# Kernel tuning notes

Measured on AMD Instinct MI355X. Metric: run time of the kernel, lower is better.

## Reference

```python
"""Two layers of a hybrid parallel-branch backbone for a flow-matching generator over latent tokens.

Inputs:
  x      (BATCH, SEQ, D_MODEL)    noisy latent tokens (flattened grid, row = t // GRID_W, col = t % GRID_W)
  c      (BATCH, D_MODEL)         per-sample conditioning vector (timestep + pooled condition)
  ctx    (BATCH, CTX_LEN, D_MODEL) context tokens, an un-noised prefix processed by the same layers
  c_ctx  (D_MODEL,)               learned constant conditioning vector for context tokens
  per-layer weights stacked over DEPTH.
Output:
  (BATCH, SEQ, D_MODEL) latent stream after DEPTH layers.

Each layer: sandwich RMSNorm with adaLN shift/scale/gate, one combined input projection feeding two
parallel token mixers (windowed GQA with sink logits, differential attention), each widened with a SiLU
gate path, projected to D_MODEL, merged by per-channel sigmoid gates, then one output projection.
"""
import math
import jax, jax.numpy as jnp
from jax import lax
import numpy as np

D_MODEL = 2048
BATCH = 2
SEQ = 8192
DEPTH = 2

GRID_W = 64
CTX_LEN = 256
HEAD_DIM = 128
A_Q_HEADS = D_MODEL // HEAD_DIM
A_KV_HEADS = A_Q_HEADS // 4
A_GROUP = A_Q_HEADS // A_KV_HEADS
WINDOW = 128
BLOCK = 128
B_QK_DIM = HEAD_DIM
B_V_DIM = 2 * B_QK_DIM
B_HEADS = D_MODEL // B_V_DIM
A_WIDTH = A_Q_HEADS * HEAD_DIM
A_KV_WIDTH = A_KV_HEADS * HEAD_DIM
B_QK_WIDTH = B_HEADS * 2 * B_QK_DIM
B_WIDTH = B_HEADS * B_V_DIM
KV_SPLITS = (A_KV_WIDTH, A_KV_WIDTH, B_QK_WIDTH, B_WIDTH)
Q_SPLITS = (A_WIDTH, A_WIDTH, B_QK_WIDTH, B_WIDTH, D_MODEL, D_MODEL)
KV_COLS = sum(KV_SPLITS)
Q_COLS = sum(Q_SPLITS)
IN_COLS = KV_COLS + Q_COLS
ROPE_THETA = 10000.0
EPS = 1e-6
NEG = -1e30
ADA_STD = 0.5


def rmsnorm(x, g):
    xf = x.astype(jnp.float32)
    y = xf * lax.rsqrt(jnp.mean(xf * xf, axis=-1, keepdims=True) + EPS)
    return (y * g.astype(jnp.float32)).astype(x.dtype)


def split_cols(p, sizes):
    idx = np.cumsum(sizes)[:-1].tolist()
    return jnp.split(p, idx, axis=-1)


def axial_rope_tables(n_lat):
    rows = n_lat // GRID_W
    r = jnp.repeat(jnp.arange(rows, dtype=jnp.float32), GRID_W)
    col = jnp.tile(jnp.arange(GRID_W, dtype=jnp.float32), rows)
    n_freq = HEAD_DIM // 4
    inv = ROPE_THETA ** (-jnp.arange(n_freq, dtype=jnp.float32) / n_freq)
    ang = jnp.concatenate([r[:, None] * inv, col[:, None] * inv], axis=-1)
    return jnp.cos(ang), jnp.sin(ang)


def apply_rope(x, cos, sin):
    half = x.shape[-1] // 2
    x1, x2 = x[..., :half], x[..., half:]
    c = cos[None, :, None, :].astype(x.dtype)
    s = sin[None, :, None, :].astype(x.dtype)
    return jnp.concatenate([x1 * c - x2 * s, x2 * c + x1 * s], axis=-1)


def adaln(cvec, w, b):
    m = jax.nn.silu(cvec) @ w + b
    return jnp.split(m, 3, axis=-1)


def window_gqa_latent(q, k, v, k_ctx, v_ctx, sink):
    B, S = q.shape[0], q.shape[1]
    C = k_ctx.shape[1]
    nb = S // BLOCK
    scale = HEAD_DIM ** -0.5
    qb = q.reshape(B, nb, BLOCK, A_KV_HEADS, A_GROUP, HEAD_DIM) * scale
    pad = ((0, 0), (BLOCK, BLOCK), (0, 0), (0, 0))
    kb = jnp.pad(k, pad).reshape(B, nb + 2, BLOCK, A_KV_HEADS, HEAD_DIM)
    vb = jnp.pad(v, pad).reshape(B, nb + 2, BLOCK, A_KV_HEADS, HEAD_DIM)
    kw = jnp.concatenate([kb[:, :-2], kb[:, 1:-1], kb[:, 2:]], axis=2)
    vw = jnp.concatenate([vb[:, :-2], vb[:, 1:-1], vb[:, 2:]], axis=2)
    s_loc = jnp.einsum('bnqhgd,bnkhd->bnhgqk', qb, kw).astype(jnp.float32)
    blk = jnp.arange(nb)[:, None, None]
    qpos = blk * BLOCK + jnp.arange(BLOCK)[None, :, None]
    kpos = (blk - 1) * BLOCK + jnp.arange(3 * BLOCK)[None, None, :]
    valid = (kpos >= 0) & (kpos < S) & (jnp.abs(qpos - kpos) <= WINDOW)
    s_loc = jnp.where(valid[None, :, None, None], s_loc, NEG)
    s_ctx = jnp.einsum('bnqhgd,bchd->bnhgqc', qb, k_ctx).astype(jnp.float32)
    s_sink = jnp.broadcast_to(sink.astype(jnp.float32).reshape(1, 1, A_KV_HEADS, A_GROUP, 1, 1),
                              s_ctx.shape[:-1] + (1,))
    p = jax.nn.softmax(jnp.concatenate([s_loc, s_ctx, s_sink], axis=-1), axis=-1)
    p_loc = p[..., :3 * BLOCK].astype(v.dtype)
    p_ctx = p[..., 3 * BLOCK:3 * BLOCK + C].astype(v.dtype)
    o = (jnp.einsum('bnhgqk,bnkhd->bnqhgd', p_loc, vw)
         + jnp.einsum('bnhgqc,bchd->bnqhgd', p_ctx, v_ctx))
    return o.reshape(B, S, A_WIDTH)


def window_gqa_context(q, k, v, sink):
    B, C = q.shape[0], q.shape[1]
    qg = q.reshape(B, C, A_KV_HEADS, A_GROUP, HEAD_DIM) * (HEAD_DIM ** -0.5)
    s = jnp.einsum('bqhgd,bkhd->bhgqk', qg, k).astype(jnp.float32)
    s_sink = jnp.broadcast_to(sink.astype(jnp.float32).reshape(1, A_KV_HEADS, A_GROUP, 1, 1),
                              s.shape[:-1] + (1,))
    p = jax.nn.softmax(jnp.concatenate([s, s_sink], axis=-1), axis=-1)[..., :C].astype(v.dtype)
    o = jnp.einsum('bhgqk,bkhd->bqhgd', p, v)
    return o.reshape(B, C, A_WIDTH)


def diff_attn_latent(q, k_all, v_all, lam):
    B, S = q.shape[0], q.shape[1]
    nb = S // BLOCK
    qb = jnp.moveaxis(q.reshape(B, nb, BLOCK, B_HEADS, 2, B_QK_DIM) * (B_QK_DIM ** -0.5), 1, 0)

    def one_block(qblk):
        s = jnp.einsum('bqhmd,bkhmd->bhmqk', qblk, k_all).astype(jnp.float32)
        p = jax.nn.softmax(s, axis=-1)
        pd = (p[:, :, 0] - lam * p[:, :, 1]).astype(v_all.dtype)
        return jnp.einsum('bhqk,bkhe->bqhe', pd, v_all)

    o = lax.map(one_block, qb)
    return jnp.moveaxis(o, 0, 1).reshape(B, S, B_HEADS, B_V_DIM)


def diff_attn_context(q, k, v, lam):
    s = jnp.einsum('bqhmd,bkhmd->bhmqk', q * (B_QK_DIM ** -0.5), k).astype(jnp.float32)
    p = jax.nn.softmax(s, axis=-1)
    pd = (p[:, :, 0] - lam * p[:, :, 1]).astype(v.dtype)
    return jnp.einsum('bhqk,bkhe->bqhe', pd, v)


def diff_output(o, g_sub, lam_init):
    B, L = o.shape[0], o.shape[1]
    return (rmsnorm(o, g_sub) * (1.0 - lam_init)).reshape(B, L, B_WIDTH)


def branch_merge(o_a, z_a, o_b, z_b, g_a, g_b, wpa, wpb, wo):
    y_a = (o_a * jax.nn.silu(z_a)) @ wpa
    y_b = (o_b * jax.nn.silu(z_b)) @ wpb
    return (jax.nn.sigmoid(g_a) * y_a + jax.nn.sigmoid(g_b) * y_b) @ wo


def setup_inputs(seed: int = 0) -> dict:
    key = jax.random.key(seed)
    ks = jax.random.split(key, 16)
    f32 = jnp.float32
    D = D_MODEL
    nrm = lambda k, shape, s: jax.random.normal(k, shape, f32) * s
    return {
        "x": nrm(ks[0], (BATCH, SEQ, D), 1.0),
        "c": nrm(ks[1], (BATCH, D), 1.0),
        "ctx": nrm(ks[2], (BATCH, CTX_LEN, D), 1.0),
        "c_ctx": nrm(ks[3], (D,), 1.0),
        "w_ada": nrm(ks[4], (DEPTH, D, 3 * D), ADA_STD * D ** -0.5),
        "b_ada": nrm(ks[5], (DEPTH, 3 * D), 0.01),
        "g_pre": 1.0 + nrm(ks[6], (DEPTH, D), 0.02),
        "g_post": 1.0 + nrm(ks[7], (DEPTH, D), 0.02),
        "w_in": nrm(ks[8], (DEPTH, D, IN_COLS), D ** -0.5),
        "sink": nrm(ks[9], (DEPTH, A_Q_HEADS), 1.0),
        "lam_qk": nrm(ks[10], (DEPTH, 4, B_QK_DIM), 0.1),
        "g_subln": 1.0 + nrm(ks[11], (DEPTH, B_V_DIM), 0.02),
        "w_proj_a": nrm(ks[12], (DEPTH, A_WIDTH, D), A_WIDTH ** -0.5),
        "w_proj_b": nrm(ks[13], (DEPTH, B_WIDTH, D), B_WIDTH ** -0.5),
        "w_out": nrm(ks[14], (DEPTH, D, D), D ** -0.5),
    }


def reference(x, c, ctx, c_ctx, w_ada, b_ada, g_pre, g_post, w_in, sink, lam_qk, g_subln,
              w_proj_a, w_proj_b, w_out):
    B, S = x.shape[0], x.shape[1]
    C = ctx.shape[1]
    cos, sin = axial_rope_tables(S)
    for l in range(DEPTH):
        last = l == DEPTH - 1
        lam_init = 0.8 - 0.6 * math.exp(-0.3 * l)
        lq1, lk1, lq2, lk2 = [t.astype(jnp.float32) for t in lam_qk[l]]
        lam = jnp.exp(jnp.sum(lq1 * lk1)) - jnp.exp(jnp.sum(lq2 * lk2)) + lam_init

        sh_x, sc_x, gt_x = adaln(c, w_ada[l], b_ada[l])
        sh_c, sc_c, gt_c = adaln(c_ctx, w_ada[l], b_ada[l])
        hx = rmsnorm(x, g_pre[l]) * (1.0 + sc_x[:, None]) + sh_x[:, None]
        hc = rmsnorm(ctx, g_pre[l]) * (1.0 + sc_c) + sh_c

        px = hx @ w_in[l]
        k_a, v_a, k_b, v_b = split_cols(px[..., :KV_COLS], KV_SPLITS)
        q_a, z_a, q_b, z_b, g_a, g_b = split_cols(px[..., KV_COLS:], Q_SPLITS)
        q_a = apply_rope(q_a.reshape(B, S, A_Q_HEADS, HEAD_DIM), cos, sin)
        k_a = apply_rope(k_a.reshape(B, S, A_KV_HEADS, HEAD_DIM), cos, sin)
        v_a = v_a.reshape(B, S, A_KV_HEADS, HEAD_DIM)
        q_b = apply_rope(q_b.reshape(B, S, 2 * B_HEADS, B_QK_DIM), cos, sin).reshape(B, S, B_HEADS, 2, B_QK_DIM)
        k_b = apply_rope(k_b.reshape(B, S, 2 * B_HEADS, B_QK_DIM), cos, sin).reshape(B, S, B_HEADS, 2, B_QK_DIM)
        v_b = v_b.reshape(B, S, B_HEADS, B_V_DIM)

        pc_kv = hc @ w_in[l][:, :KV_COLS]
        kc_a, vc_a, kc_b, vc_b = split_cols(pc_kv, KV_SPLITS)
        kc_a = kc_a.reshape(B, C, A_KV_HEADS, HEAD_DIM)
        vc_a = vc_a.reshape(B, C, A_KV_HEADS, HEAD_DIM)
        kc_b = kc_b.reshape(B, C, B_HEADS, 2, B_QK_DIM)
        vc_b = vc_b.reshape(B, C, B_HEADS, B_V_DIM)

        o_a = window_gqa_latent(q_a, k_a, v_a, kc_a, vc_a, sink[l])
        k_all = jnp.concatenate([kc_b, k_b], axis=1)
        v_all = jnp.concatenate([vc_b, v_b], axis=1)
        o_b = diff_output(diff_attn_latent(q_b, k_all, v_all, lam), g_subln[l], lam_init)
        out_x = branch_merge(o_a, z_a, o_b, z_b, g_a, g_b, w_proj_a[l], w_proj_b[l], w_out[l])

        if not last:
            pc_q = hc @ w_in[l][:, KV_COLS:]
            qc_a, zc_a, qc_b, zc_b, gc_a, gc_b = split_cols(pc_q, Q_SPLITS)
            oc_a = window_gqa_context(qc_a.reshape(B, C, A_Q_HEADS, HEAD_DIM), kc_a, vc_a, sink[l])
            oc_b = diff_output(diff_attn_context(qc_b.reshape(B, C, B_HEADS, 2, B_QK_DIM), kc_b, vc_b, lam),
                               g_subln[l], lam_init)
            out_c = branch_merge(oc_a, zc_a, oc_b, zc_b, gc_a, gc_b, w_proj_a[l], w_proj_b[l], w_out[l])
            ctx = ctx + gt_c * rmsnorm(out_c, g_post[l])

        x = x + gt_x[:, None] * rmsnorm(out_x, g_post[l])
    return x
```

## Files before the change

### kernel.hip

```cpp
#include <hip/hip_runtime.h>
#include <hip/hip_bf16.h>
#include <hip/hip_cooperative_groups.h>
#include <cstdio>
#include <cstdint>
#include <cmath>
namespace cg = cooperative_groups;

constexpr int DM = 2048, NB = 2, SEQ = 8192, DEPTH = 2, CTX = 256;
constexpr int RPB = CTX + SEQ;
constexpr int MROWS = NB * RPB;
constexpr int INC = 17408;
constexpr int C_KA = 0, C_VA = 512, C_KB = 1024, C_VB = 3072, C_QA = 5120, C_ZA = 7168, C_QB = 9216, C_ZB = 11264, C_GA = 13312, C_GB = 15360;
constexpr float EPS = 1e-6f;

namespace pg8 {
#define PG8_LAS __attribute__((address_space(3)))
typedef unsigned short bf16_t;
typedef short bf16x8 __attribute__((ext_vector_type(8)));
typedef float f32x4 __attribute__((ext_vector_type(4)));
typedef unsigned u32x4 __attribute__((ext_vector_type(4)));
constexpr int BM = 256, BK = 64, HALF = 128, HTB = HALF * BK * 2  , STAGE_BYTES = 8 * HTB, NXCD = 8, WGM = 8;

__host__ __device__ __forceinline__ int lds_byte(int r, int c) { const int st = (r >> 4) * 2 + (c >> 5), rr = r & 15, cc = c & 31, ob = rr * 64 + cc * 2; return st * 1024 + (ob ^ (((ob >> 9) & 1) << 5)); }
__host__ __device__ __forceinline__ void stage_rc(int b, int& R, int& C) { const int st = b / 1024, sb = b % 1024, swz = sb ^ (((sb >> 9) & 1) << 5); R = (st >> 1) * 16 + swz / 64; C = (st & 1) * 32 + (swz % 64) / 2; }
// ... 640 lines not shown
    if ((++_sp & 255u) == 0u) { if (xb_ld(&(bar)[XB_TMO])) break; if (_sp > XB_SPIN_CAP) { atomicAdd(&(bar)[XB_TMO], 1u); break; } } } } while (0)

struct XcdBarrier {
    unsigned* bar; unsigned x;
    volatile LAS unsigned* st;
};

__device__ __forceinline__ XcdBarrier xcd_barrier_post(unsigned* bar, volatile LAS unsigned* st) {
    XcdBarrier b; b.bar = bar; b.x = xb_xcc_id(); b.st = st;
    if (threadIdx.x == 0) (void)xb_add(&bar[XB_XCNT(b.x)], 1u);
    return b;
}
__device__ __forceinline__ void xcd_barrier_complete(unsigned* bar, unsigned x, unsigned& nloc, unsigned& nx) {
    const unsigned G = gridDim.x * gridDim.y * gridDim.z;
    unsigned sum, cnt, mine, sp = 0u;
    for (;;) {
        sum = 0u; cnt = 0u; mine = 0u;
#pragma unroll
        for (unsigned j = 0; j < 16; ++j) { const unsigned c = xb_ld(&bar[XB_XCNT(j)]); sum += c; cnt += (c > 0u) ? 1u : 0u; mine = (j == x) ? c : mine; }
        if (sum == G) break;
        __builtin_amdgcn_s_sleep(1);
        if ((++sp & 255u) == 0u) { if (xb_ld(&bar[XB_TMO])) break; if (sp > XB_SPIN_CAP) { atomicAdd(&bar[XB_TMO], 1u); break; } }
    }
    nloc = mine > 0u ? mine : 1u; nx = cnt > 0u ? cnt : 1u;
}

__device__ __forceinline__ void xcd_barrier(const XcdBarrier& b) {
    asm volatile("s_waitcnt vmcnt(0)" ::: "memory");
    __syncthreads();
    if (threadIdx.x == 0) {
        unsigned* bar = b.bar;
        __builtin_amdgcn_s_waitcnt(0);
        unsigned nloc = b.st[0], nx = b.st[1];
        if (nloc == 0u) { xcd_barrier_complete(bar, b.x, nloc, nx); b.st[0] = nloc; b.st[1] = nx; }
        const unsigned old = xb_add(&bar[XB_XSUB(b.x)], 1u);
        const unsigned gen = old / nloc;
        if (old + 1u == (gen + 1u) * nloc) {
            __builtin_amdgcn_fence(__ATOMIC_RELEASE, "agent");
            asm volatile("s_waitcnt vmcnt(0)" ::: "memory");
            const unsigned og = xb_add(&bar[XB_TOP], 1u);
            const unsigned tg = og / nx;
            if (og + 1u == (tg + 1u) * nx) xb_add(&bar[XB_TOPGEN], 1u);
            else XB_SPIN(xb_ld(&bar[XB_TOPGEN]) == tg, bar);
            __builtin_amdgcn_fence(__ATOMIC_ACQUIRE, "agent");
            xb_add(&bar[XB_XGEN(b.x)], 1u);
            asm volatile("s_waitcnt vmcnt(0)" ::: "memory");
        } else {
            XB_SPIN(xb_ld(&bar[XB_XGEN(b.x)]) == gen, bar);
            __builtin_amdgcn_fence(__ATOMIC_ACQUIRE, "agent");
            asm volatile("s_waitcnt vmcnt(0)" ::: "memory");
        }
    }
    __syncthreads();
}

#define FRESH_IDS int tid_ = threadIdx.x; asm volatile("" : "+v"(tid_)); const int tid = tid_, lane = tid & 63, wave = __builtin_amdgcn_readfirstlane(tid >> 6); (void)lane; (void)wave;

__device__ __forceinline__ float wave_sum(float v) {
#pragma unroll
    for (int o = 1; o < 64; o <<= 1) v += __shfl_xor(v, o);
    return v;
}
__device__ __forceinline__ void p0_transpose_item(const float* W, int K, int N, bf16* WT, int row_off, LAS float* scr, int item, int lane) {
    const int nblk = N / 32, kb = item / nblk, nb = item % nblk, k0 = 64 * kb, n0 = 32 * nb;
#pragma unroll
    for (int i = 0; i < 32; ++i) { const int kk = 2 * i + (lane >> 5); scr[kk * 33 + (lane & 31)] = W[(size_t)(k0 + kk) * N + n0 + (lane & 31)]; }
    LDS_WAIT(); asm volatile("" ::: "memory");
    const int c = lane & 7;
#pragma unroll
    for (int j = 0; j < 4; ++j) { const int n = (lane >> 3) + 8 * j; const LAS float* s = scr + (8 * c) * 33 + n;
        v4u o; o.x = pk2(s[0 * 33], s[1 * 33]); o.y = pk2(s[2 * 33], s[3 * 33]); o.z = pk2(s[4 * 33], s[5 * 33]); o.w = pk2(s[6 * 33], s[7 * 33]);
        *(GAS v4u*)(WT + (size_t)(row_off + n0 + n) * K + k0 + 8 * c) = o; }
    LDS_WAIT(); asm volatile("" ::: "memory");
}

#define GW_LOOP(var, n) for (int var = F.vcu * NWAVES + wave; var < (n); var += F.G * NWAVES)

__device__ __forceinline__ int win_row_off(int n0) {
    const int tile = n0 >> 8; const bool rope = tile < 2 || (tile >= 4 && tile < 12) || (tile >= 20 && tile < 28) || (tile >= 36 && tile < 44);
    if (!rope) return 0;
    const int w = n0 & 255, hsel = w >> 7, half = (w >> 6) & 1, i = w & 63;
    return (half * 128 + hsel * 64 + i) - w;
}
__device__ __forceinline__ void ph_prologue(Frame& F) {
    FRESH_IDS
    for (int ait = F.vcu; ait < 192; ait += F.G) {
        const int l = ait / 96, n0 = (ait % 96) * 64;
        LAS float* sv = (LAS float*)F.lds;
        LAS float* red = (LAS float*)(F.lds + 32768);
        for (int k = tid; k < DM; k += NWAVES * 64) { sv[k] = siluf(F.c[k]); sv[DM + k] = siluf(F.c[DM + k]); sv[2 * DM + k] = siluf(F.c_ctx[k]); }
        __syncthreads();
        const float* W = F.w_ada + (size_t)l * DM * 6144 + n0 + lane;
        float a0 = 0.f, a1 = 0.f, a2 = 0.f;
        const int kb = wave * 256;
#pragma unroll 32
        for (int k = 0; k < 256; ++k) { const float w = W[(size_t)(kb + k) * 6144]; a0 += sv[kb + k] * w; a1 += sv[DM + kb + k] * w; a2 += sv[2 * DM + kb + k] * w; }
        red[(wave * 3 + 0) * 64 + lane] = a0; red[(wave * 3 + 1) * 64 + lane] = a1; red[(wave * 3 + 2) * 64 + lane] = a2;
        __syncthreads();
        if (wave < 3) { float s = 0.f;
#pragma unroll
            for (int w = 0; w < 8; ++w) s += red[(w * 3 + wave) * 64 + lane];
            float* mod = (float*)(F.ws + WS_MOD);
            mod[(size_t)(l * 3 + wave) * 6144 + n0 + lane] = s + F.b_ada[(size_t)l * 6144 + n0 + lane]; }
        __syncthreads();
    }
    { float* ct = (float*)(F.ws + WS_COS); float* st = (float*)(F.ws + WS_SIN);
      for (int i = (F.vcu * NWAVES * 64) + tid; i < SEQ * 64; i += F.G * NWAVES * 64) {
          const int t = i >> 6, j = i & 63, f = j & 31; const float pos = (float)((j < 32) ? (t >> 6) : (t & 63));
          const float inv = expf(-(float)f * (9.210340371976184f / 32.f)); const float ang = pos * inv;
          ct[i] = cosf(ang); st[i] = sinf(ang); } }
    LAS float* scr = (LAS float*)(F.lds + wave * 16384);
    constexpr int I_IN = (DM / 64) * (INC / 32), I_P = (DM / 64) * (DM / 32);
    bf16* WinT = (bf16*)(F.ws + WS_WINT); bf16* WpT = (bf16*)(F.ws + WS_WPT);
    GW_LOOP(it, I_IN + 6 * I_P) {
        if (it < I_IN) { p0_transpose_item(F.w_in, DM, INC, WinT, win_row_off(32 * (it % (INC / 32))), scr, it, lane); continue; }
        const int r = it - I_IN, mi = r / I_P, ii = r % I_P, l = mi / 3, w = mi % 3;
        const float* W = (w == 0 ? F.w_pa : (w == 1 ? F.w_pb : F.w_out)) + (size_t)l * DM * DM;
        p0_transpose_item(W, DM, DM, WpT + (size_t)mi * DM * DM, 0, scr, ii, lane);
    }
}

__device__ __forceinline__ void ph_hnorm(Frame& F, int l, const float* xcur, const float* ctxcur) {
    FRESH_IDS
    bf16* H = (bf16*)(F.ws + WS_S0);
    const float* gp = F.g_pre + (size_t)l * DM;
    GW_LOOP(row, MROWS) {
        const int b = row / RPB, rr = row % RPB; const float* src; int v;
        if (rr < CTX) { src = ctxcur + (size_t)(b * CTX + rr) * DM; v = 2; } else { src = xcur + (size_t)(b * SEQ + rr - CTX) * DM; v = b; }
        const float* md = (const float*)(F.ws + WS_MOD) + (size_t)(l * 3 + v) * 6144;
        f32x4 xv[8]; float s = 0.f;
#pragma unroll
        for (int j = 0; j < 8; ++j) { xv[j] = ((const f32x4*)src)[lane + 64 * j]; s += (xv[j].x * xv[j].x + xv[j].y * xv[j].y) + (xv[j].z * xv[j].z + xv[j].w * xv[j].w); }
        const float rs = rsqrtf(wave_sum(s) * (1.f / DM) + EPS);
#pragma unroll
        for (int j = 0; j < 8; ++j) { const int q = lane + 64 * j;
            const f32x4 g = ((const f32x4*)gp)[q], sh = ((const f32x4*)md)[q], sc = ((const f32x4*)(md + DM))[q];
            const f32x4 y = (xv[j] * rs) * g * (sc + 1.f) + sh;
            v2u o; o.x = pk2(y.x, y.y); o.y = pk2(y.z, y.w);
            *(v2u*)(H + (size_t)row * DM + 4 * q) = o; }
    }
}

__device__ __forceinline__ void ph_rope(Frame& F) {
    FRESH_IDS
    bf16* PX = (bf16*)(F.ws + WS_PX);
    const float* ct = (const float*)(F.ws + WS_COS); const float* st = (const float*)(F.ws + WS_SIN);
    const unsigned total = (unsigned)NB * SEQ * 52 * 8;
    for (unsigned idx = (unsigned)(F.vcu * NWAVES * 64 + tid); idx < total; idx += (unsigned)(F.G * NWAVES * 64)) {
        const unsigned ch = idx & 7, hr = idx >> 3, hh = hr % 52, rowL = hr / 52, b = rowL / SEQ, t = rowL % SEQ;
        const int col = (hh < 4) ? (C_KA + hh * 128) : (hh < 20) ? (C_KB + (hh - 4) * 128) : (hh < 36) ? (C_QA + (hh - 20) * 128) : (C_QB + (hh - 36) * 128);
        bf16* p = PX + (size_t)(b * RPB + CTX + t) * INC + col + ch * 8;
        const v4u x1 = *(const v4u*)p, x2 = *(const v4u*)(p + 64);
        const f32x4 c0 = *(const f32x4*)(ct + t * 64 + ch * 8), c1 = *(const f32x4*)(ct + t * 64 + ch * 8 + 4);
        const f32x4 s0 = *(const f32x4*)(st + t * 64 + ch * 8), s1 = *(const f32x4*)(st + t * 64 + ch * 8 + 4);
        v4u y1, y2;
#define ROPE2(W, CA, SA, CB, SB) { const float a0 = bflo(x1.W), a1 = bfhi(x1.W), b0 = bflo(x2.W), b1 = bfhi(x2.W); \
            y1.W = pk2(a0 * CA - b0 * SA, a1 * CB - b1 * SB); y2.W = pk2(b0 * CA + a0 * SA, b1 * CB + a1 * SB); }
        ROPE2(x, c0.x, s0.x, c0.y, s0.y) ROPE2(y, c0.z, s0.z, c0.w, s0.w) ROPE2(z, c1.x, s1.x, c1.y, s1.y) ROPE2(w, c1.z, s1.z, c1.w, s1.w)
#undef ROPE2
        *(v4u*)p = y1; *(v4u*)(p + 64) = y2;
    }
}

__device__ __forceinline__ void ph_convert_win(Frame& F, int l) {
    FRESH_IDS
    LAS float* scr = (LAS float*)(F.lds + wave * 16384);
    constexpr int I_IN = (DM / 64) * (INC / 32);
    bf16* WinT = (bf16*)(F.ws + WS_WINT);
    GW_LOOP(it, I_IN) p0_transpose_item(F.w_in + (size_t)l * DM * INC, DM, INC, WinT, win_row_off(32 * (it % (INC / 32))), scr, it, lane);
}

__device__ __forceinline__ void ph_attn(Frame& F, int l, char* lds) {
    const att::bf16* PX = (const att::bf16*)(F.ws + WS_PX);
    att::bf16* OA = (att::bf16*)(F.ws + WS_S0);
    att::bf16* OB0 = (att::bf16*)(F.ws + WS_S0 + SLOT);
    const float NINF = -INFINITY;
    const int nB = 1024, nA = 1024, nC = (l == 0) ? 64 : 0;
    for (int u = F.vcu; u < nB + nA + nC; u += F.G) {
        if (u < nB) {
            const int hd = u >> 5, qb = u & 31, b = hd >> 4, h8 = (hd >> 1) & 7, m = hd & 1;
            const size_t qrow = (size_t)b * RPB + CTX + qb * 256, krow = (size_t)b * RPB;
            att::attn_body_v256(PX + qrow * INC + C_QB + (h8 * 2 + m) * 128, PX + krow * INC + C_KB + (h8 * 2 + m) * 128, PX + krow * INC + C_VB + h8 * 256,
                                OB0 + (size_t)m * (SLOT / 2) + qrow * DM + h8 * 256, RPB / 64, F.lds);
            __syncthreads();
        } else if (u < nB + nA) {
            const int v = u - nB, b = v >> 9, kvh = (v >> 7) & 3, qb = v & 127, q0 = qb * 64;
            const int lo = (q0 - 128 > 0) ? q0 - 128 : 0, he = (q0 + 192 < SEQ) ? q0 + 192 : SEQ, nloc = (he - lo) >> 6;
            const size_t qrow = (size_t)b * RPB + CTX + q0, krow = (size_t)b * RPB;
            att::attn_body_a(PX + qrow * INC + C_QA + kvh * 512, PX + krow * INC + C_KA + kvh * 128, PX + krow * INC + C_VA + kvh * 128,
                             OA + qrow * DM + kvh * 512, 4 + nloc, 4, lo, q0, F.sink + l * 16 + kvh * 4, F.lds);
            __syncthreads();
        } else {
            const int v = u - nB - nA;
            if (v < 32) {
                const int hd = v, b = hd >> 4, h8 = (hd >> 1) & 7, m = hd & 1; const size_t krow = (size_t)b * RPB;
                att::attn_body_v256(PX + krow * INC + C_QB + (h8 * 2 + m) * 128, PX + krow * INC + C_KB + (h8 * 2 + m) * 128, PX + krow * INC + C_VB + h8 * 256,
                                    OB0 + (size_t)m * (SLOT / 2) + krow * DM + h8 * 256, 4, F.lds);
                __syncthreads();
            } else {
                const int w = v - 32, b = w >> 4, kvh = (w >> 2) & 3, cb = w & 3; const size_t krow = (size_t)b * RPB, qrow = krow + cb * 64;
                att::attn_body_a(PX + qrow * INC + C_QA + kvh * 512, PX + krow * INC + C_KA + kvh * 128, PX + krow * INC + C_VA + kvh * 128,
                                 OA + qrow * DM + kvh * 512, 4, 4, 0, 0, F.sink + l * 16 + kvh * 4, F.lds);
                __syncthreads();
            }
        }
    }
}

__device__ __forceinline__ void ph_post(Frame& F, int l) {
    FRESH_IDS
    const bf16* PX = (const bf16*)(F.ws + WS_PX);
    const bf16* OA = (const bf16*)(F.ws + WS_S0); const bf16* OB0 = (const bf16*)(F.ws + WS_S0 + SLOT); const bf16* OB1 = (const bf16*)(F.ws + WS_S0 + 2 * SLOT);
    bf16* GA = (bf16*)(F.ws + WS_S0 + 3 * SLOT); bf16* GB = (bf16*)(F.ws + WS_S0 + 4 * SLOT);
    const float lam_init = 0.8f - 0.6f * expf(-0.3f * (float)l);
    const float* lq = F.lam_qk + (size_t)l * 512;
    const float d1 = wave_sum(lq[lane] * lq[128 + lane] + lq[64 + lane] * lq[192 + lane]);
    const float d2 = wave_sum(lq[256 + lane] * lq[384 + lane] + lq[320 + lane] * lq[448 + lane]);
    const float lam = expf(d1) - expf(d2) + lam_init;
    const f32x4 gs0 = ((const f32x4*)(F.g_subln + (size_t)l * 256))[2 * (lane & 31)] * (1.f - lam_init), gs1 = ((const f32x4*)(F.g_subln + (size_t)l * 256))[2 * (lane & 31) + 1] * (1.f - lam_init);
    GW_LOOP(row, MROWS) {
        if (l != 0 && (row % RPB) < CTX) continue;
        const size_t ro = (size_t)row * DM + 8 * lane, rp = (size_t)row * INC + 8 * lane;
        v4u oa[4], za[4], o0[4], o1[4], zb[4];
#pragma unroll
        for (int j = 0; j < 4; ++j) { oa[j] = *(const v4u*)(OA + ro + 512 * j); za[j] = *(const v4u*)(PX + rp + C_ZA + 512 * j);
            o0[j] = *(const v4u*)(OB0 + ro + 512 * j); o1[j] = *(const v4u*)(OB1 + ro + 512 * j); zb[j] = *(const v4u*)(PX + rp + C_ZB + 512 * j); }
#pragma unroll
        for (int j = 0; j < 4; ++j) { v4u o;
#define GA2(W) o.W = pk2(bflo(oa[j].W) * siluf(bflo(za[j].W)), bfhi(oa[j].W) * siluf(bfhi(za[j].W)));
            GA2(x) GA2(y) GA2(z) GA2(w)
#undef GA2
            *(v4u*)(GA + ro + 512 * j) = o; }
#pragma unroll
        for (int j = 0; j < 4; ++j) {
            f32x4 da, db;
            da.x = bflo(o0[j].x) - lam * bflo(o1[j].x); da.y = bfhi(o0[j].x) - lam * bfhi(o1[j].x); da.z = bflo(o0[j].y) - lam * bflo(o1[j].y); da.w = bfhi(o0[j].y) - lam * bfhi(o1[j].y);
            db.x = bflo(o0[j].z) - lam * bflo(o1[j].z); db.y = bfhi(o0[j].z) - lam * bfhi(o1[j].z); db.z = bflo(o0[j].w) - lam * bflo(o1[j].w); db.w = bfhi(o0[j].w) - lam * bfhi(o1[j].w);
            float ss = ((da.x * da.x + da.y * da.y) + (da.z * da.z + da.w * da.w)) + ((db.x * db.x + db.y * db.y) + (db.z * db.z + db.w * db.w));
#pragma unroll
            for (int o_ = 1; o_ < 32; o_ <<= 1) ss += __shfl_xor(ss, o_);
            const float rs = rsqrtf(ss * (1.f / 256.f) + EPS);
            const f32x4 ya = da * rs * gs0, yb = db * rs * gs1;
            v4u o; o.x = pk2(ya.x * siluf(bflo(zb[j].x)), ya.y * siluf(bfhi(zb[j].x))); o.y = pk2(ya.z * siluf(bflo(zb[j].y)), ya.w * siluf(bfhi(zb[j].y)));
            o.z = pk2(yb.x * siluf(bflo(zb[j].z)), yb.y * siluf(bfhi(zb[j].z))); o.w = pk2(yb.z * siluf(bflo(zb[j].w)), yb.w * siluf(bfhi(zb[j].w)));
            *(v4u*)(GB + ro + 512 * j) = o; }
    }
}

__device__ __forceinline__ void ph_merge(Frame& F, int l) {
    FRESH_IDS
    const bf16* PX = (const bf16*)(F.ws + WS_PX);
    const bf16* YA = (const bf16*)(F.ws + WS_S0); const bf16* YB = (const bf16*)(F.ws + WS_S0 + SLOT); bf16* MG = (bf16*)(F.ws + WS_S0 + 2 * SLOT);
    const unsigned total = (unsigned)MROWS * (DM / 8);
    for (unsigned i = (unsigned)(F.vcu * NWAVES * 64 + tid); i < total; i += (unsigned)(F.G * NWAVES * 64)) {
        const unsigned row = i >> 8, c = (i & 255) * 8;
        if (l != 0 && (row % RPB) < CTX) continue;
        const v4u ya = *(const v4u*)(YA + (size_t)row * DM + c), yb = *(const v4u*)(YB + (size_t)row * DM + c);
        const v4u ga = *(const v4u*)(PX + (size_t)row * INC + C_GA + c), gb = *(const v4u*)(PX + (size_t)row * INC + C_GB + c);
        v4u o;
#define MRG(W) o.W = pk2(sigmf(bflo(ga.W)) * bflo(ya.W) + sigmf(bflo(gb.W)) * bflo(yb.W), sigmf(bfhi(ga.W)) * bfhi(ya.W) + sigmf(bfhi(gb.W)) * bfhi(yb.W));
        MRG(x) MRG(y) MRG(z) MRG(w)
#undef MRG
        *(v4u*)(MG + (size_t)row * DM + c) = o;
    }
}

__device__ __forceinline__ void ph_res(Frame& F, int l, const float* xcur, const float* ctxcur) {
    FRESH_IDS
    const bf16* OX = (const bf16*)(F.ws + WS_S0 + 3 * SLOT);
    bf16* H = (bf16*)(F.ws + WS_S0);
    const float* gp = F.g_post + (size_t)l * DM;
    const bool nxt = (l + 1 < DEPTH);
    const float* gpn = F.g_pre + (size_t)(l + 1) * DM;
    GW_LOOP(row, MROWS) {
        const int b = row / RPB, rr = row % RPB; const float* src; float* dst; int v;
        if (rr < CTX) { if (!nxt) continue; src = ctxcur + (size_t)(b * CTX + rr) * DM; dst = nullptr; v = 2; }
        else { src = xcur + (size_t)(b * SEQ + rr - CTX) * DM; dst = F.out + (size_t)(b * SEQ + rr - CTX) * DM; v = b; }
        const float* gt = (const float*)(F.ws + WS_MOD) + (size_t)(l * 3 + v) * 6144 + 2 * DM;
        f32x4 ov[8]; float s = 0.f;
#pragma unroll
        for (int j = 0; j < 8; ++j) { const v2u w = *(const v2u*)(OX + (size_t)row * DM + 4 * (lane + 64 * j));
            ov[j] = (f32x4){bflo(w.x), bfhi(w.x), bflo(w.y), bfhi(w.y)}; s += (ov[j].x * ov[j].x + ov[j].y * ov[j].y) + (ov[j].z * ov[j].z + ov[j].w * ov[j].w); }
        const float rs = rsqrtf(wave_sum(s) * (1.f / DM) + EPS);
        float s2 = 0.f;
#pragma unroll
        for (int j = 0; j < 8; ++j) { const int q = lane + 64 * j;
            const f32x4 g = ((const f32x4*)gp)[q], gate = ((const f32x4*)gt)[q], xr = ((const f32x4*)src)[q];
            ov[j] = xr + gate * ((ov[j] * rs) * g);
            if (dst) ((f32x4*)dst)[q] = ov[j];
            s2 += (ov[j].x * ov[j].x + ov[j].y * ov[j].y) + (ov[j].z * ov[j].z + ov[j].w * ov[j].w); }
        if (nxt) {
            const float* md = (const float*)(F.ws + WS_MOD) + (size_t)((l + 1) * 3 + v) * 6144;
            const float rs2 = rsqrtf(wave_sum(s2) * (1.f / DM) + EPS);
#pragma unroll
            for (int j = 0; j < 8; ++j) { const int q = lane + 64 * j;
                const f32x4 g = ((const f32x4*)gpn)[q], sh = ((const f32x4*)md)[q], sc = ((const f32x4*)(md + DM))[q];
                const f32x4 y = (ov[j] * rs2) * g * (sc + 1.f) + sh;
                v2u o; o.x = pk2(y.x, y.y); o.y = pk2(y.z, y.w);
                *(v2u*)(H + (size_t)row * DM + 4 * q) = o; }
        }
    }
}

__device__ __forceinline__ void run_gemm_in(Frame& F, const bf16* A, const bf16* Bt, bf16* O) {
    pg8::Gemm g{A, Bt, MROWS, INC, DM}; pg8::RowSkipOrder S; S.init(INC, F.G, (int)blockIdx.x, false);
    pg8::EpiRope E{O, INC, (const float*)(F.ws + WS_COS), (const float*)(F.ws + WS_SIN)};
    pg8::gemm_phase<pg8::EpiRope, pg8::RowSkipOrder, true, true>(F.lds, g, S, E);
}
__device__ __forceinline__ void run_gemm_skip(Frame& F, const bf16* A, const bf16* Bt, bf16* O, bool skip) {
    pg8::Gemm g{A, Bt, MROWS, DM, DM}; pg8::RowSkipOrder S; S.init(DM, F.G, (int)blockIdx.x, skip);
    pg8::EpiBf16 E{O, DM};
    pg8::gemm_phase<pg8::EpiBf16, pg8::RowSkipOrder, true, true>(F.lds, g, S, E);
}
template <bool ADD>
__device__ __forceinline__ void run_gemm_gate(Frame& F, const bf16* A, const bf16* Bt, bf16* O, const bf16* T, const bf16* G, bool skip) {
    const int cid = ADD ? (int)((blockIdx.x + F.G / 2) % F.G) : (int)blockIdx.x;
    pg8::Gemm g{A, Bt, MROWS, DM, DM}; pg8::RowSkipOrder S; S.init(DM, F.G, cid, skip);
    pg8::EpiGate<ADD> E{O, T, G, DM, INC};
    pg8::gemm_phase<pg8::EpiGate<ADD>, pg8::RowSkipOrder, true, true>(F.lds, g, S, E);
}

struct Args { const float* in[15]; float* out; unsigned char* ws; };
__global__ void __launch_bounds__(NWAVES * 64, 2) fwd_mega(Args args) {
    extern __shared__ __attribute__((aligned(16))) unsigned char lds[];
    cg::grid_group grid = cg::this_grid();
    Frame F;
    F.lds = (LAS unsigned char*)lds;
    F.G = gridDim.x; { const int bx = blockIdx.x; F.vcu = (F.G % 8 == 0) ? (bx % 8) * (F.G / 8) + bx / 8 : bx; }
    F.x = args.in[0]; F.c = args.in[1]; F.ctx = args.in[2]; F.c_ctx = args.in[3]; F.w_ada = args.in[4]; F.b_ada = args.in[5]; F.g_pre = args.in[6]; F.g_post = args.in[7];
    F.w_in = args.in[8]; F.sink = args.in[9]; F.lam_qk = args.in[10]; F.g_subln = args.in[11]; F.w_pa = args.in[12]; F.w_pb = args.in[13]; F.w_out = args.in[14];
    F.out = args.out; F.ws = args.ws;
    volatile LAS unsigned* MISC = (volatile LAS unsigned*)(F.lds + 149504);
    if (threadIdx.x < 32) MISC[threadIdx.x] = 0u;
    __syncthreads();
    const XcdBarrier bar = xcd_barrier_post((unsigned*)(F.ws + WS_BAR), MISC + 8);
    bf16* WinT = (bf16*)(F.ws + WS_WINT); bf16* WpT = (bf16*)(F.ws + WS_WPT); bf16* PX = (bf16*)(F.ws + WS_PX);
    bf16* S0 = (bf16*)(F.ws + WS_S0); bf16* S1 = (bf16*)(F.ws + WS_S0 + SLOT); bf16* S2 = (bf16*)(F.ws + WS_S0 + 2 * SLOT); bf16* S3 = (bf16*)(F.ws + WS_S0 + 3 * SLOT); bf16* S4 = (bf16*)(F.ws + WS_S0 + 4 * SLOT);

    ph_prologue(F);
    grid.sync();
#pragma unroll 1
    for (int l = 0; l < DEPTH; ++l) {
        const float* xcur = (l == 0) ? F.x : F.out;
        const float* ctxcur = (l == 0) ? F.ctx : (const float*)(F.ws + WS_CTX1);
        if (l == 0) { ph_hnorm(F, l, xcur, ctxcur); xcd_barrier(bar); }
        run_gemm_in(F, S0, WinT, PX);
        xcd_barrier(bar);
        ph_attn(F, l, (char*)lds);
        xcd_barrier(bar);
        ph_post(F, l);
        if (l + 1 < DEPTH) ph_convert_win(F, l + 1);
        xcd_barrier(bar);
        run_gemm_gate<false>(F, S3, WpT + (size_t)(l * 3 + 0) * DM * DM, S0, S0, PX + C_GA, l != 0);
        xcd_barrier(bar);
        run_gemm_gate<true>(F, S4, WpT + (size_t)(l * 3 + 1) * DM * DM, S2, S0, PX + C_GB, l != 0);
        xcd_barrier(bar);
        run_gemm_skip(F, S2, WpT + (size_t)(l * 3 + 2) * DM * DM, S3, l != 0);
        xcd_barrier(bar);
        ph_res(F, l, xcur, ctxcur);
        if (l + 1 < DEPTH) xcd_barrier(bar);
    }
}

extern "C" void kernel_launch(void* const* d_in, const int* in_sizes, int n_in, void* d_out, int out_size, void* d_ws, size_t ws_size, hipStream_t stream) {
    static int grid = 0;
    if (grid == 0) {
        if (n_in != 15 || out_size != NB * SEQ * DM || ws_size < WS_END) { fprintf(stderr, "kernel_launch: unexpected shapes: n_in %d out %d ws %zu (need %zu)\n", n_in, out_size, ws_size, (size_t)WS_END); grid = -1; return; }
        int dev = 0, cus = 0, per_cu = 0;
        if (hipGetDevice(&dev) != hipSuccess || hipDeviceGetAttribute(&cus, hipDeviceAttributeMultiprocessorCount, dev) != hipSuccess) { grid = -1; return; }
        if (hipFuncSetAttribute((const void*)fwd_mega, hipFuncAttributeMaxDynamicSharedMemorySize, LDS_BYTES) != hipSuccess) { fprintf(stderr, "kernel_launch: hipFuncSetAttribute failed\n"); grid = -1; return; }
        if (hipOccupancyMaxActiveBlocksPerMultiprocessor(&per_cu, (const void*)fwd_mega, NWAVES * 64, LDS_BYTES) != hipSuccess || per_cu < 1) { fprintf(stderr, "kernel_launch: occupancy query says %d\n", per_cu); per_cu = 1; }
        (void)hipGetLastError();
        grid = cus * per_cu;
    }
    if (grid < 0) return;
    if (hipMemsetAsync((char*)d_ws + WS_BAR, 0, WS_BAR_BYTES, stream) != hipSuccess) { fprintf(stderr, "kernel_launch: memset of the barrier words failed\n"); return; }
    Args a{};
    for (int i = 0; i < 15; ++i) a.in[i] = (const float*)d_in[i];
    a.out = (float*)d_out; a.ws = (unsigned char*)d_ws;
    void* kargs[] = {&a};
    hipError_t e = hipLaunchCooperativeKernel((const void*)fwd_mega, dim3(grid), dim3(NWAVES * 64), kargs, LDS_BYTES, stream);
    if (e != hipSuccess) fprintf(stderr, "kernel_launch: cooperative launch failed: %s (grid %d)\n", hipGetErrorString(e), grid);
}
```

Measured before the change: 7.289 ms.

## Split context rows into a small direct-MFMA GEMM and drop one grid barrier

The projection GEMMs now always skip the context rows. Those rows (needed only on non-final layers) go to a small register-only MFMA GEMM that fuses the two gated branch projections and their sigmoid merge. Because the gated-A GEMM's output and the gated-B GEMM's accumulate are both handled inside the row-skipped path, the barrier between them is removed. The staggered block-id ordering of the second gate GEMM is also dropped. The risks are a race between the gate-A write and the gate-B read-modify-write of the same tiles without a barrier, and an unoptimized small GEMM that reads from global memory without LDS staging.

```diff
diff --git a/kernel.hip b/kernel.hip
--- a/kernel.hip
+++ b/kernel.hip
@@ -966,6 +966,39 @@
     }
 }
 
+typedef short sg_bf16x8 __attribute__((ext_vector_type(8)));
+template <bool DUAL>
+__device__ __forceinline__ void small_ctx_gemm(Frame& F, const bf16* A0, const bf16* W0, const bf16* A1, const bf16* W1, const bf16* PXg, bf16* O) {
+    FRESH_IDS
+    const int fr = lane & 15, fq = lane >> 4, wc = wave & 3, wr = wave >> 2;
+    for (int t = F.vcu; t < 8 * 32; t += F.G) {
+        const int tr = t >> 5, tc = t & 31;
+        const int c0 = tr * 64 + wr * 32, b = c0 >> 8;
+        const size_t row0 = (size_t)b * RPB + (c0 & 255);
+        const int col0 = tc * 64 + wc * 16;
+        f32x4 acc[2][2] = {};
+#pragma unroll
+        for (int gsel = 0; gsel < (DUAL ? 2 : 1); ++gsel) {
+            const bf16* Ap = (gsel ? A1 : A0) + (row0 + fr) * DM + 8 * fq;
+            const bf16* Bp = (gsel ? W1 : W0) + (size_t)(col0 + fr) * DM + 8 * fq;
+#pragma unroll 8
+            for (int k = 0; k < DM; k += 32) {
+                const sg_bf16x8 a0 = *(const sg_bf16x8*)(Ap + k), a1 = *(const sg_bf16x8*)(Ap + 16 * DM + k), bb = *(const sg_bf16x8*)(Bp + k);
+                acc[gsel][0] = __builtin_amdgcn_mfma_f32_16x16x32_bf16(bb, a0, acc[gsel][0], 0, 0, 0);
+                acc[gsel][1] = __builtin_amdgcn_mfma_f32_16x16x32_bf16(bb, a1, acc[gsel][1], 0, 0, 0);
+            }
+        }
+#pragma unroll
+        for (int rb = 0; rb < 2; ++rb) { const size_t row = row0 + rb * 16 + fr; const int col = col0 + 4 * fq;
+            f32x4 v = acc[0][rb];
+            if (DUAL) { const v2u ga = *(const v2u*)(PXg + row * INC + C_GA + col), gb = *(const v2u*)(PXg + row * INC + C_GB + col); const f32x4 w = acc[1][rb];
+                v.x = sigmf(bflo(ga.x)) * v.x + sigmf(bflo(gb.x)) * w.x; v.y = sigmf(bfhi(ga.x)) * v.y + sigmf(bfhi(gb.x)) * w.y;
+                v.z = sigmf(bflo(ga.y)) * v.z + sigmf(bflo(gb.y)) * w.z; v.w = sigmf(bfhi(ga.y)) * v.w + sigmf(bfhi(gb.y)) * w.w; }
+            v2u o; o.x = pk2(v.x, v.y); o.y = pk2(v.z, v.w);
+            *(v2u*)(O + row * DM + col) = o; }
+    }
+}
+
 __device__ __forceinline__ void run_gemm_in(Frame& F, const bf16* A, const bf16* Bt, bf16* O) {
     pg8::Gemm g{A, Bt, MROWS, INC, DM}; pg8::RowSkipOrder S; S.init(INC, F.G, (int)blockIdx.x, false);
     pg8::EpiRope E{O, INC, (const float*)(F.ws + WS_COS), (const float*)(F.ws + WS_SIN)};
@@ -978,8 +1011,7 @@
 }
 template <bool ADD>
 __device__ __forceinline__ void run_gemm_gate(Frame& F, const bf16* A, const bf16* Bt, bf16* O, const bf16* T, const bf16* G, bool skip) {
-    const int cid = ADD ? (int)((blockIdx.x + F.G / 2) % F.G) : (int)blockIdx.x;
-    pg8::Gemm g{A, Bt, MROWS, DM, DM}; pg8::RowSkipOrder S; S.init(DM, F.G, cid, skip);
+    pg8::Gemm g{A, Bt, MROWS, DM, DM}; pg8::RowSkipOrder S; S.init(DM, F.G, (int)blockIdx.x, skip);
     pg8::EpiGate<ADD> E{O, T, G, DM, INC};
     pg8::gemm_phase<pg8::EpiGate<ADD>, pg8::RowSkipOrder, true, true>(F.lds, g, S, E);
 }
@@ -1015,11 +1047,12 @@
         ph_post(F, l);
         if (l + 1 < DEPTH) ph_convert_win(F, l + 1);
         xcd_barrier(bar);
-        run_gemm_gate<false>(F, S3, WpT + (size_t)(l * 3 + 0) * DM * DM, S0, S0, PX + C_GA, l != 0);
+        run_gemm_gate<false>(F, S3, WpT + (size_t)(l * 3 + 0) * DM * DM, S0, S0, PX + C_GA, true);
+        run_gemm_gate<true>(F, S4, WpT + (size_t)(l * 3 + 1) * DM * DM, S2, S0, PX + C_GB, true);
+        if (l + 1 < DEPTH) small_ctx_gemm<true>(F, S3, WpT + (size_t)(l * 3 + 0) * DM * DM, S4, WpT + (size_t)(l * 3 + 1) * DM * DM, PX, S2);
         xcd_barrier(bar);
-        run_gemm_gate<true>(F, S4, WpT + (size_t)(l * 3 + 1) * DM * DM, S2, S0, PX + C_GB, l != 0);
-        xcd_barrier(bar);
-        run_gemm_skip(F, S2, WpT + (size_t)(l * 3 + 2) * DM * DM, S3, l != 0);
+        run_gemm_skip(F, S2, WpT + (size_t)(l * 3 + 2) * DM * DM, S3, true);
+        if (l + 1 < DEPTH) small_ctx_gemm<false>(F, S2, WpT + (size_t)(l * 3 + 2) * DM * DM, nullptr, nullptr, PX, S3);
         xcd_barrier(bar);
         ph_res(F, l, xcur, ctxcur);
         if (l + 1 < DEPTH) xcd_barrier(bar);
```

Measured after the change: 7.262 ms. No clear change (-0.4%).
